# Kernel tuning notes

Hardware: AMD Instinct MI355X
Metric: run time of the kernel (lower is better)

## Reference

```python
"""Two layers of a hybrid decoder trunk with parallel head groups (Hymba-style).

Each layer:
  h = h + W_o concat[ A(xn), B(xn), C(xn) ],  xn = RMSNorm(h)
     A: chunked causal spatial-gating MLP (gMLP SGU, 128-position chunks, 4 heads x 128)
     B: short gated convolution  B * conv3(C * x)      (4 channel groups x 128)
     C: gated DeltaNet, short conv on q/k/v, per-head decay, chunked (8 heads x 128)
  h = h + W2 relu(W1 RMSNorm(h))^2                   (squared-ReLU MLP, 4*D)
  h = h + (p[i] W_pp) * sigmoid(RMSNorm(h) W_pg)     (per-layer input embedding)
final RMSNorm.

Inputs: x (BATCH, SEQ, D_MODEL), p (DEPTH, BATCH, SEQ, 256), per-layer weights stacked on a
leading DEPTH axis. Output: (BATCH, SEQ, D_MODEL).
"""
import math
import jax, jax.numpy as jnp
from jax import lax
import numpy as np

D_MODEL = 2048
BATCH = 4
SEQ = 4096
DEPTH = 2

PLE_DIM = 256
SG_HEADS = 4
SG_HEAD_DIM = 128
SG_WIDTH = SG_HEADS * SG_HEAD_DIM
SG_CHUNK = 128
SC_GROUPS = 4
SC_GROUP_DIM = 128
SC_WIDTH = SC_GROUPS * SC_GROUP_DIM
SC_KERNEL = 3
GDN_HEADS = 8
GDN_HEAD_DIM = 128
GDN_WIDTH = GDN_HEADS * GDN_HEAD_DIM
GDN_CONV = 4
GDN_CHUNK = 64

MIX_WIDTH = SG_WIDTH + SC_WIDTH + GDN_WIDTH
D_FF = 4 * D_MODEL
EPS = 1e-6

IN_SIZES = (2 * SG_WIDTH, 3 * SC_WIDTH, 3 * GDN_WIDTH, GDN_WIDTH, GDN_HEADS, GDN_HEADS)
IN_COLS = int(sum(IN_SIZES))
IN_SPLITS = [int(s) for s in np.cumsum(IN_SIZES)[:-1]]


def rmsnorm(x, g):
    x32 = x.astype(jnp.float32)
    y = x32 * lax.rsqrt(jnp.mean(x32 * x32, axis=-1, keepdims=True) + EPS)
    return (y * g).astype(x.dtype)


def group_rmsnorm(x, g, n_groups):
    shp = x.shape
    xg = x.reshape(shp[:-1] + (n_groups, shp[-1] // n_groups))
    y = rmsnorm(xg, g.reshape(n_groups, shp[-1] // n_groups))
    return y.reshape(shp)


def layernorm(x, g, b):
    x32 = x.astype(jnp.float32)
    mu = jnp.mean(x32, axis=-1, keepdims=True)
    var = jnp.mean(jnp.square(x32 - mu), axis=-1, keepdims=True)
    return ((x32 - mu) * lax.rsqrt(var + EPS) * g + b).astype(x.dtype)


def causal_dwconv(x, w):
    K = w.shape[0]
    S = x.shape[1]
    xp = jnp.pad(x, ((0, 0), (K - 1, 0), (0, 0)))
    y = xp[:, 0:S] * w[0]
    for j in range(1, K):
        y = y + xp[:, j:j + S] * w[j]
    return y


def spatial_gating(u, v, ln_g, ln_b, w_s, b_s):
    Bsz, S, _ = v.shape
    nc = S // SG_CHUNK
    vh = v.reshape(Bsz, nc, SG_CHUNK, SG_HEADS, SG_HEAD_DIM)
    vh = layernorm(vh, ln_g.reshape(SG_HEADS, SG_HEAD_DIM), ln_b.reshape(SG_HEADS, SG_HEAD_DIM))
    w_causal = jnp.tril(w_s)
    f = jnp.einsum('hts,bnshd->bnthd', w_causal, vh) + jnp.transpose(b_s)[None, None, :, :, None]
    return u * f.reshape(Bsz, S, SG_WIDTH)


def gated_delta_chunked(q, k, v, g, beta):
    """Gated delta rule S_t = a_t S_{t-1} (I - b_t k_t k_t^T) + b_t k_t v_t^T, o_t = S_t^T q_t.
    q, k: (B, S, H, Dk) l2-normalised; v: (B, S, H, Dv); g: (B, S, H) log decay; beta: (B, S, H).
    Computed in float32 with WY chunks of GDN_CHUNK. Returns (B, S, H, Dv)."""
    Bsz, S, H, Dk = q.shape
    Dv = v.shape[-1]
    L = GDN_CHUNK
    nc = S // L

    def chunk4(t):
        return t.reshape(Bsz, nc, L, H, t.shape[-1]).transpose(0, 3, 1, 2, 4)

    def chunk3(t):
        return t.reshape(Bsz, nc, L, H).transpose(0, 3, 1, 2)

    q = chunk4(q.astype(jnp.float32)) * (Dk ** -0.5)
    k = chunk4(k.astype(jnp.float32))
    v = chunk4(v.astype(jnp.float32))
    gc = jnp.cumsum(chunk3(g.astype(jnp.float32)), axis=-1)
    beta = chunk3(beta.astype(jnp.float32))

    incl = jnp.tril(jnp.ones((L, L), dtype=bool))
    strict = jnp.tril(jnp.ones((L, L), dtype=bool), -1)
    diff = gc[..., :, None] - gc[..., None, :]
    decay_incl = jnp.where(incl, jnp.exp(jnp.where(incl, diff, 0.0)), 0.0)
    decay_strict = jnp.where(strict, decay_incl, 0.0)

    kb = k * beta[..., None]
    vb = v * beta[..., None]
    A = jnp.einsum('bhnid,bhnjd->bhnij', kb, k) * decay_strict
    eye = jnp.eye(L, dtype=jnp.float32)
    rhs = jnp.concatenate([vb, kb * jnp.exp(gc)[..., None]], axis=-1)
    sol = lax.linalg.triangular_solve(A + eye, rhs, left_side=True, lower=True,
                                      transpose_a=False, conjugate_a=False, unit_diagonal=True)
    value, kcd = sol[..., :Dv], sol[..., Dv:]

    intra = jnp.einsum('bhnid,bhnjd->bhnij', q, k) * decay_incl
    q_exp = q * jnp.exp(gc)[..., None]
    k_tail = k * jnp.exp(gc[..., -1:] - gc)[..., None]
    g_last = jnp.exp(gc[..., -1])

    def step(state, inp):
        qe, kc, val, intra_c, kt, gl = inp
        v_new = val - jnp.einsum('bhld,bhdv->bhlv', kc, state)
        o = jnp.einsum('bhld,bhdv->bhlv', qe, state) + jnp.einsum('bhij,bhjv->bhiv', intra_c, v_new)
        state = state * gl[..., None, None] + jnp.einsum('bhld,bhlv->bhdv', kt, v_new)
        return state, o

    xs = (jnp.moveaxis(q_exp, 2, 0), jnp.moveaxis(kcd, 2, 0), jnp.moveaxis(value, 2, 0),
          jnp.moveaxis(intra, 2, 0), jnp.moveaxis(k_tail, 2, 0), jnp.moveaxis(g_last, 2, 0))
    s0 = jnp.zeros((Bsz, H, Dk, Dv), jnp.float32)
    _, o = lax.scan(step, s0, xs)
    return o.transpose(1, 0, 3, 2, 4).reshape(Bsz, S, H, Dv)


def l2norm(x):
    x32 = x.astype(jnp.float32)
    return x32 * lax.rsqrt(jnp.sum(x32 * x32, axis=-1, keepdims=True) + EPS)


def hybrid_layer(h, p_i, norm_mix, w_in, sg_ln_g, sg_ln_b, sg_w, sg_b, sc_conv, gdn_conv,
                 gdn_a_log, gdn_dt_bias, gdn_norm, out_norm_a, out_norm_b, w_o, norm_ffn,
                 w_ff1, w_ff2, norm_ple, w_ple_gate, w_ple_proj):
    Bsz, S, _ = h.shape
    xn = rmsnorm(h, norm_mix)
    proj = xn @ w_in
    sg_uv, sc_bcx, gdn_qkv, gdn_z, gdn_a, gdn_b = jnp.split(proj, IN_SPLITS, axis=-1)

    u, v = jnp.split(jax.nn.gelu(sg_uv), 2, axis=-1)
    ya = spatial_gating(u, v, sg_ln_g, sg_ln_b, sg_w, sg_b)
    ya = group_rmsnorm(ya, out_norm_a, SG_HEADS)

    gb, gc_, xin = jnp.split(sc_bcx, 3, axis=-1)
    yb = gb * causal_dwconv(gc_ * xin, sc_conv)
    yb = group_rmsnorm(yb, out_norm_b, SC_GROUPS)

    qkv = jax.nn.silu(causal_dwconv(gdn_qkv, gdn_conv))
    q, k, vv = jnp.split(qkv, 3, axis=-1)
    q = l2norm(q.reshape(Bsz, S, GDN_HEADS, GDN_HEAD_DIM))
    k = l2norm(k.reshape(Bsz, S, GDN_HEADS, GDN_HEAD_DIM))
    vv = vv.reshape(Bsz, S, GDN_HEADS, GDN_HEAD_DIM)
    g = -jnp.exp(gdn_a_log.astype(jnp.float32)) * jax.nn.softplus(
        gdn_a.astype(jnp.float32) + gdn_dt_bias.astype(jnp.float32))
    beta = jax.nn.sigmoid(gdn_b.astype(jnp.float32))
    o = gated_delta_chunked(q, k, vv, g, beta)
    z = gdn_z.reshape(Bsz, S, GDN_HEADS, GDN_HEAD_DIM).astype(jnp.float32)
    yc = (rmsnorm(o, gdn_norm) * jax.nn.silu(z)).reshape(Bsz, S, GDN_WIDTH).astype(h.dtype)

    h = h + jnp.concatenate([ya, yb, yc], axis=-1) @ w_o

    hn = rmsnorm(h, norm_ffn)
    h = h + jnp.square(jax.nn.relu(hn @ w_ff1)) @ w_ff2

    hn = rmsnorm(h, norm_ple)
    h = h + (p_i @ w_ple_proj) * jax.nn.sigmoid(hn @ w_ple_gate)
    return h


def setup_inputs(seed: int = 0) -> dict:
    key = jax.random.key(seed)
    ks = jax.random.split(key, 24)

    def nrm(k, shape, scale):
        return jax.random.normal(k, shape, jnp.float32) * scale

    def gain(k, w):
        return 1.0 + nrm(k, (DEPTH, w), 0.02)

    dt = jnp.exp(jax.random.uniform(ks[11], (DEPTH, GDN_HEADS), jnp.float32,
                                    math.log(1e-3), math.log(1e-1)))
    return {
        "x": nrm(ks[0], (BATCH, SEQ, D_MODEL), 1.0),
        "p": nrm(ks[1], (DEPTH, BATCH, SEQ, PLE_DIM), 1.0),
        "norm_mix": gain(ks[2], D_MODEL),
        "w_in": nrm(ks[3], (DEPTH, D_MODEL, IN_COLS), D_MODEL ** -0.5),
        "sg_ln_g": gain(ks[4], SG_WIDTH),
        "sg_ln_b": nrm(ks[5], (DEPTH, SG_WIDTH), 0.02),
        "sg_w": nrm(ks[6], (DEPTH, SG_HEADS, SG_CHUNK, SG_CHUNK), 0.5 * SG_CHUNK ** -0.5),
        "sg_b": 1.0 + nrm(ks[7], (DEPTH, SG_HEADS, SG_CHUNK), 0.1),
        "sc_conv": nrm(ks[8], (DEPTH, SC_KERNEL, SC_WIDTH), SC_KERNEL ** -0.5),
        "gdn_conv": nrm(ks[9], (DEPTH, GDN_CONV, 3 * GDN_WIDTH), GDN_CONV ** -0.5),
        "gdn_a_log": jnp.log(jax.random.uniform(ks[10], (DEPTH, GDN_HEADS), jnp.float32, 1.0, 16.0)),
        "gdn_dt_bias": dt + jnp.log(-jnp.expm1(-dt)),
        "gdn_norm": gain(ks[12], GDN_HEAD_DIM),
        "out_norm_a": gain(ks[13], SG_WIDTH),
        "out_norm_b": gain(ks[14], SC_WIDTH),
        "w_o": nrm(ks[15], (DEPTH, MIX_WIDTH, D_MODEL), MIX_WIDTH ** -0.5),
        "norm_ffn": gain(ks[16], D_MODEL),
        "w_ff1": nrm(ks[17], (DEPTH, D_MODEL, D_FF), D_MODEL ** -0.5),
        "w_ff2": nrm(ks[18], (DEPTH, D_FF, D_MODEL), D_FF ** -0.5),
        "norm_ple": gain(ks[19], D_MODEL),
        "w_ple_gate": nrm(ks[20], (DEPTH, D_MODEL, D_MODEL), D_MODEL ** -0.5),
        "w_ple_proj": nrm(ks[21], (DEPTH, PLE_DIM, D_MODEL), PLE_DIM ** -0.5),
        "norm_final": 1.0 + nrm(ks[22], (D_MODEL,), 0.02),
    }


def reference(x, p, norm_mix, w_in, sg_ln_g, sg_ln_b, sg_w, sg_b, sc_conv, gdn_conv,
              gdn_a_log, gdn_dt_bias, gdn_norm, out_norm_a, out_norm_b, w_o, norm_ffn,
              w_ff1, w_ff2, norm_ple, w_ple_gate, w_ple_proj, norm_final):
    h = x
    for i in range(DEPTH):
        h = hybrid_layer(h, p[i], norm_mix[i], w_in[i], sg_ln_g[i], sg_ln_b[i], sg_w[i], sg_b[i],
                         sc_conv[i], gdn_conv[i], gdn_a_log[i], gdn_dt_bias[i], gdn_norm[i],
                         out_norm_a[i], out_norm_b[i], w_o[i], norm_ffn[i], w_ff1[i], w_ff2[i],
                         norm_ple[i], w_ple_gate[i], w_ple_proj[i])
    return rmsnorm(h, norm_final)
```

## Files before the change

### kernel.hip

```cpp
#include <hip/hip_runtime.h>
#include <hip/hip_cooperative_groups.h>
#include <cstdio>
#include <cstdint>
#include <cstddef>
namespace cg = cooperative_groups;

#ifndef MK_COOP
#define MK_COOP 1
#endif

#define LAS __attribute__((address_space(3)))
typedef unsigned short bf16_t;
typedef short bf16x8 __attribute__((ext_vector_type(8)));
typedef float f32x4 __attribute__((ext_vector_type(4)));
typedef float f32x2 __attribute__((ext_vector_type(2)));
typedef unsigned u32x4 __attribute__((ext_vector_type(4)));
typedef unsigned u32x2 __attribute__((ext_vector_type(2)));

namespace pg8 {
constexpr int BM = 256, BK = 64, HALF = 128, HTB = HALF * BK * 2, STAGE_BYTES = 8 * HTB, NXCD = 8, WGM = 8;
__host__ __device__ __forceinline__ int lds_byte(int r, int c) { const int st = (r >> 4) * 2 + (c >> 5), rr = r & 15, cc = c & 31, ob = rr * 64 + cc * 2; return st * 1024 + (ob ^ (((ob >> 9) & 1) << 5)); }
__host__ __device__ __forceinline__ void stage_rc(int b, int& R, int& C) { const int st = b / 1024, sb = b % 1024, swz = sb ^ (((sb >> 9) & 1) << 5); R = (st >> 1) * 16 + swz / 64; C = (st & 1) * 32 + (swz % 64) / 2; }
__host__ __device__ __forceinline__ int perm32(int rho) { const int n = rho >> 4, i = rho & 15; return 8 * (i >> 2) + 4 * n + (i & 3); }

// ... 133 lines not shown
__device__ __forceinline__ unsigned pk2(float lo, float hi) { return pg8::cvt_pk_bf16(lo, hi); }
__device__ __forceinline__ float bf2f(unsigned short v) { return __uint_as_float((unsigned)v << 16); }
__device__ __forceinline__ float bflo(unsigned w) { return __uint_as_float(w << 16); }
__device__ __forceinline__ float bfhi(unsigned w) { return __uint_as_float(w & 0xffff0000u); }
__device__ __forceinline__ float wave_sum(float v) {
#pragma unroll
    for (int o = 1; o < 64; o <<= 1) v += __shfl_xor(v, o);
    return v;
}
__device__ __forceinline__ float sigmoidf_(float x) { return 1.0f / (1.0f + __expf(-x)); }
__device__ __forceinline__ float gelu_tanh(float x) { const float y = 1.5957691216057308f * x * (1.0f + 0.044715f * x * x); return x / (1.0f + __expf(-y)); }
__device__ __forceinline__ bf16x8 pack8(const f32x4 a, const f32x4 b) {
    u32x4 w; w.x = pk2(a[0], a[1]); w.y = pk2(a[2], a[3]); w.z = pk2(b[0], b[1]); w.w = pk2(b[2], b[3]);
    return __builtin_bit_cast(bf16x8, w);
}
__host__ __device__ __forceinline__ int kperm(int d) { return (d & ~31) + 8 * ((d >> 2) & 3) + 4 * ((d >> 4) & 1) + (d & 3); }
#define LDS_WAIT() asm volatile("s_waitcnt lgkmcnt(0)" ::: "memory")
#define LBAR() do { asm volatile("s_waitcnt lgkmcnt(0)" ::: "memory"); __builtin_amdgcn_s_barrier(); asm volatile("" ::: "memory"); } while (0)

#define EPI_LOOP_BEGIN  _Pragma("unroll") for (int ai = 0; ai < 2; ++ai) _Pragma("unroll") for (int m = 0; m < 4; ++m) { const int row = u.pm * 256 + ai * 128 + wr * 64 + m * 16 + fr; \
                        _Pragma("unroll") for (int bj = 0; bj < 2; ++bj) { const int col = u.pn * 256 + bj * 128 + wc * 32 + 8 * fq; f32x4 v0 = acc[ai][bj][m][0], v1 = acc[ai][bj][m][1];
#define EPI_LOOP_END    } }
#define EPI_ARGS const f32x4 (&acc)[2][2][4][2], const pg8::Unit& u, int wr, int wc, int fr, int fq

struct EpiProj {
    bf16_t* P; float* AB;
    __device__ __forceinline__ void operator()(EPI_ARGS) const {
        if (u.pn < 26) {
            const bool act = u.pn < 4;
            EPI_LOOP_BEGIN
// ... 239 lines not shown
        }
        {
            const int d = t2 >> 1, kb2 = t2 & 1; const float glast = gcs[63];
#pragma unroll
            for (int k4 = 0; k4 < 4; ++k4) { float v[8];
#pragma unroll
                for (int e = 0; e < 8; ++e) { const int pos = 8 * k4 + e, qq = pos >> 3, jh = (pos >> 2) & 1, r = pos & 3; const int l = 32 * kb2 + 16 * jh + 4 * qq + r; v[e] = bf2f(Kb[l * 136 + d]) * __expf(glast - gcs[l]); }
                u32x4 o; o.x = pk2(v[0], v[1]); o.y = pk2(v[2], v[3]); o.z = pk2(v[4], v[5]); o.w = pk2(v[6], v[7]);
                *(u32x4*)(g_ktT + d * 64 + 32 * kb2 + 8 * k4) = o; }
        }
        if (t2 == 0) GL[item] = egc[63];
    }
    LBAR();
}

__device__ __forceinline__ void gdn_scan(LAS unsigned char* L, int bh, const unsigned char* GDN, const float* GL, const bf16_t* P, const float* gnorm, bf16_t* MIX, int tid) {
    const int h = bh & 7, b = bh >> 3;
    const int wave = tid >> 6, lane = tid & 63, q4 = lane >> 4, c15 = lane & 15;
    LAS unsigned char* Lq = L;
    LAS unsigned char* Lk = L + 17408;
    LAS unsigned char* Lt = L + 34816;
    LAS unsigned char* Li = L + 53248;
    LAS unsigned char* Lv = L + 62464;
    LAS float* Lo = (LAS float*)(L + 80896);
    f32x4 S[8];
#pragma unroll
    for (int T = 0; T < 8; ++T) S[T] = (f32x4){0.f, 0.f, 0.f, 0.f};
    u32x4 pf[9];
    const int c0 = tid, c1 = tid + 512;
    const int fl = tid >> 3, fpart = tid & 7;
    LAS float* Lg = (LAS float*)(L + 114688);
    if (tid < 128) Lg[tid] = gnorm[tid];
#define SCAN_LOAD(nn) do { const unsigned char* gb_ = GDN + (size_t)(bh * 64 + (nn)) * GDN_ITEM; \
        pf[0] = *(const u32x4*)(gb_ + c0 * 16); pf[1] = *(const u32x4*)(gb_ + c1 * 16); \
        pf[2] = *(const u32x4*)(gb_ + 16384 + c0 * 16); pf[3] = *(const u32x4*)(gb_ + 16384 + c1 * 16); \
        pf[4] = *(const u32x4*)(gb_ + 32768 + c0 * 16); pf[5] = *(const u32x4*)(gb_ + 32768 + c1 * 16); \
        pf[6] = *(const u32x4*)(gb_ + 65536 + c0 * 16); \
        pf[7] = *(const u32x4*)(gb_ + 49152 + c0 * 16); pf[8] = *(const u32x4*)(gb_ + 49152 + c1 * 16); } while (0)
#define SCAN_STORE() do { \
        *(LAS u32x4*)(Lq + (c0 >> 4) * 272 + (c0 & 15) * 16) = pf[0]; *(LAS u32x4*)(Lq + (c1 >> 4) * 272 + (c1 & 15) * 16) = pf[1]; \
        *(LAS u32x4*)(Lk + (c0 >> 4) * 272 + (c0 & 15) * 16) = pf[2]; *(LAS u32x4*)(Lk + (c1 >> 4) * 272 + (c1 & 15) * 16) = pf[3]; \
        *(LAS u32x4*)(Lt + (c0 >> 3) * 144 + (c0 & 7) * 16) = pf[4]; *(LAS u32x4*)(Lt + (c1 >> 3) * 144 + (c1 & 7) * 16) = pf[5]; \
        *(LAS u32x4*)(Li + (c0 >> 3) * 144 + (c0 & 7) * 16) = pf[6]; \
        *(LAS u32x4*)(Lv + (c0 >> 3) * 144 + (c0 & 7) * 16) = pf[7]; *(LAS u32x4*)(Lv + (c1 >> 3) * 144 + (c1 & 7) * 16) = pf[8]; } while (0)
    SCAN_LOAD(0); SCAN_STORE();
    float gl_next = GL[bh * 64];
    __syncthreads();
    for (int n = 0; n < 64; ++n) {
        const float gl = gl_next;
        if (n + 1 < 64) { SCAN_LOAD(n + 1); gl_next = GL[bh * 64 + n + 1]; }
        const size_t tok = (size_t)b * SEQL + n * 64 + fl;
        const u32x4 z0 = *(const u32x4*)(P + tok * PJ + C_Z + h * 128 + fpart * 16), z1 = *(const u32x4*)(P + tok * PJ + C_Z + h * 128 + fpart * 16 + 8);
        bf16x8 Sp[4];
#pragma unroll
        for (int kb = 0; kb < 4; ++kb) Sp[kb] = pack8(S[2 * kb], S[2 * kb + 1]);
        u32x2 vr[4];
#pragma unroll
        for (int t = 0; t < 4; ++t) vr[t] = *(const LAS u32x2*)(Lv + (16 * wave + c15) * 144 + (16 * t + 4 * q4) * 2);
        f32x4 pa[4], oo[4];
#pragma unroll
        for (int t = 0; t < 4; ++t) { pa[t] = (f32x4){0.f, 0.f, 0.f, 0.f}; oo[t] = (f32x4){0.f, 0.f, 0.f, 0.f}; }
#pragma unroll
        for (int hh = 0; hh < 2; ++hh) {
            bf16x8 fk[2][4], fq[2][4];
#pragma unroll
            for (int tt = 0; tt < 2; ++tt)
#pragma unroll
                for (int kb = 0; kb < 4; ++kb) { fk[tt][kb] = *(const LAS bf16x8*)(Lk + (16 * (2 * hh + tt) + c15) * 272 + (32 * kb + 8 * q4) * 2); fq[tt][kb] = *(const LAS bf16x8*)(Lq + (16 * (2 * hh + tt) + c15) * 272 + (32 * kb + 8 * q4) * 2); }
            __builtin_amdgcn_sched_barrier(0);
#pragma unroll
            for (int kb = 0; kb < 4; ++kb)
#pragma unroll
                for (int tt = 0; tt < 2; ++tt) { pa[2 * hh + tt] = __builtin_amdgcn_mfma_f32_16x16x32_bf16(fk[tt][kb], Sp[kb], pa[2 * hh + tt], 0, 0, 0); oo[2 * hh + tt] = __builtin_amdgcn_mfma_f32_16x16x32_bf16(fq[tt][kb], Sp[kb], oo[2 * hh + tt], 0, 0, 0); }
            __builtin_amdgcn_sched_barrier(0);
        }
        f32x4 Vn[4];
#pragma unroll
        for (int t = 0; t < 4; ++t) Vn[t] = (f32x4){bflo(vr[t].x), bfhi(vr[t].x), bflo(vr[t].y), bfhi(vr[t].y)} - pa[t];
        bf16x8 Vp[2];
        Vp[0] = pack8(Vn[0], Vn[1]); Vp[1] = pack8(Vn[2], Vn[3]);
        {
            bf16x8 fi[4][2], ft[4][2];
#pragma unroll
            for (int t = 0; t < 4; ++t)
#pragma unroll
                for (int kb = 0; kb < 2; ++kb) { fi[t][kb] = *(const LAS bf16x8*)(Li + (16 * t + c15) * 144 + (32 * kb + 8 * q4) * 2); ft[t][kb] = *(const LAS bf16x8*)(Lt + (16 * t + c15) * 144 + (32 * kb + 8 * q4) * 2); }
            __builtin_amdgcn_sched_barrier(0);
#pragma unroll
            for (int T = 0; T < 4; ++T) S[T] = S[T] * gl;
#pragma unroll
            for (int kb = 0; kb < 2; ++kb)
#pragma unroll
                for (int t = 0; t < 4; ++t) { oo[t] = __builtin_amdgcn_mfma_f32_16x16x32_bf16(fi[t][kb], Vp[kb], oo[t], 0, 0, 0); S[t] = __builtin_amdgcn_mfma_f32_16x16x32_bf16(ft[t][kb], Vp[kb], S[t], 0, 0, 0); }
            __builtin_amdgcn_sched_barrier(0);
        }
        {
            bf16x8 ft[4][2];
#pragma unroll
            for (int t = 0; t < 4; ++t)
#pragma unroll
                for (int kb = 0; kb < 2; ++kb) ft[t][kb] = *(const LAS bf16x8*)(Lt + (16 * (4 + t) + c15) * 144 + (32 * kb + 8 * q4) * 2);
#pragma unroll
            for (int t = 0; t < 4; ++t)
#pragma unroll
                for (int r = 0; r < 4; ++r) Lo[(16 * t + 4 * q4 + r) * 132 + 16 * wave + c15] = oo[t][r];
            __builtin_amdgcn_sched_barrier(0);
#pragma unroll
            for (int T = 4; T < 8; ++T) S[T] = S[T] * gl;
#pragma unroll
            for (int kb = 0; kb < 2; ++kb)
#pragma unroll
                for (int t = 0; t < 4; ++t) S[4 + t] = __builtin_amdgcn_mfma_f32_16x16x32_bf16(ft[t][kb], Vp[kb], S[4 + t], 0, 0, 0);
            __builtin_amdgcn_sched_barrier(0);
        }
        LBAR();
        {
            u32x4 zp0 = z0, zp1 = z1; asm volatile("" : "+v"(zp0), "+v"(zp1));
            f32x4 ov[4]; float ss = 0.f;
#pragma unroll
            for (int k = 0; k < 4; ++k) { ov[k] = *(const LAS f32x4*)(Lo + fl * 132 + fpart * 16 + 4 * k); ss += (ov[k][0] * ov[k][0] + ov[k][1] * ov[k][1]) + (ov[k][2] * ov[k][2] + ov[k][3] * ov[k][3]); }
            ss += __shfl_xor(ss, 1); ss += __shfl_xor(ss, 2); ss += __shfl_xor(ss, 4);
            const float rstd = 1.0f / sqrtf(ss * (1.0f / 128.f) + EPSF);
            float zz[16] = {bflo(zp0.x), bfhi(zp0.x), bflo(zp0.y), bfhi(zp0.y), bflo(zp0.z), bfhi(zp0.z), bflo(zp0.w), bfhi(zp0.w), bflo(zp1.x), bfhi(zp1.x), bflo(zp1.y), bfhi(zp1.y), bflo(zp1.z), bfhi(zp1.z), bflo(zp1.w), bfhi(zp1.w)};
            float res[16];
#pragma unroll
            for (int k = 0; k < 4; ++k) { const f32x4 gq = *(const LAS f32x4*)(Lg + fpart * 16 + 4 * k);
#pragma unroll
                for (int e = 0; e < 4; ++e) { const float z = zz[4 * k + e]; res[4 * k + e] = ov[k][e] * rstd * gq[e] * (z * __builtin_amdgcn_rcpf(1.0f + __expf(-z))); } }
            u32x4 w0, w1; w0.x = pk2(res[0], res[1]); w0.y = pk2(res[2], res[3]); w0.z = pk2(res[4], res[5]); w0.w = pk2(res[6], res[7]);
            w1.x = pk2(res[8], res[9]); w1.y = pk2(res[10], res[11]); w1.z = pk2(res[12], res[13]); w1.w = pk2(res[14], res[15]);
            *(u32x4*)(MIX + tok * DM + 1024 + h * 128 + fpart * 16) = w0; *(u32x4*)(MIX + tok * DM + 1024 + h * 128 + fpart * 16 + 8) = w1;
        }
        if (n + 1 < 64) SCAN_STORE();
        LBAR();
    }
#undef SCAN_LOAD
#undef SCAN_STORE
}

__device__ __forceinline__ void sgu_item(LAS unsigned char* L, int item, const bf16_t* P, const float* sgw, const float* sgb, const float* lng, const float* lnb, const float* ona, bf16_t* MIX, int tid) {
    const int h = item & 3, n = (item >> 2) & 31, b = item >> 7;
    const size_t tok0 = (size_t)b * SEQL + n * 128;
    const int wave = tid >> 6, lane = tid & 63, q4 = lane >> 4, c15 = lane & 15;
    LAS bf16_t* Wl = (LAS bf16_t*)L;
    LAS bf16_t* Vt = (LAS bf16_t*)(L + 34816);
    {
        const int t = tid >> 2, s0 = (tid & 3) * 32; const float* wr = sgw + (size_t)h * 16384 + t * 128 + s0;
#pragma unroll
        for (int k = 0; k < 4; ++k) { const f32x4 a = *(const f32x4*)(wr + 8 * k), c = *(const f32x4*)(wr + 8 * k + 4); float v[8] = {a[0], a[1], a[2], a[3], c[0], c[1], c[2], c[3]};
#pragma unroll
            for (int e = 0; e < 8; ++e) v[e] = (s0 + 8 * k + e <= t) ? v[e] : 0.f;
            u32x4 o; o.x = pk2(v[0], v[1]); o.y = pk2(v[2], v[3]); o.z = pk2(v[4], v[5]); o.w = pk2(v[6], v[7]);
// ... 29 lines not shown
        float ss[4] = {0.f, 0.f, 0.f, 0.f};
#pragma unroll
        for (int r = 0; r < 4; ++r) { const int t = 16 * wave + 4 * q4 + r; const float bias = sgb[h * 128 + t]; const bf16_t* ur = P + (tok0 + t) * PJ + C_U + h * 128 + c15;
#pragma unroll
            for (int tj = 0; tj < 8; ++tj) { const float uu = bf2f(ur[16 * tj]); const float y = uu * (D[tj][r] + bias); D[tj][r] = y; ss[r] += y * y; } }
#pragma unroll
        for (int r = 0; r < 4; ++r) { float s = ss[r]; s += __shfl_xor(s, 1); s += __shfl_xor(s, 2); s += __shfl_xor(s, 4); s += __shfl_xor(s, 8); ss[r] = 1.0f / sqrtf(s * (1.0f / 128.f) + EPSF); }
#pragma unroll
        for (int r = 0; r < 4; ++r) { const int t = 16 * wave + 4 * q4 + r; bf16_t* orow = MIX + (tok0 + t) * DM + h * 128 + c15;
#pragma unroll
            for (int tj = 0; tj < 8; ++tj) orow[16 * tj] = (bf16_t)(pk2(D[tj][r] * ss[r] * ona[h * 128 + 16 * tj + c15], 0.f) & 0xffffu); }
    }
    __syncthreads();
}

__device__ __forceinline__ void unpack8(const u32x4 w, float (&v)[8]) { v[0] = bflo(w.x); v[1] = bfhi(w.x); v[2] = bflo(w.y); v[3] = bfhi(w.y); v[4] = bflo(w.z); v[5] = bfhi(w.z); v[6] = bflo(w.w); v[7] = bfhi(w.w); }
__device__ __forceinline__ void shortconv_token(int tok, const bf16_t* P, const float* scw, const float* onb, bf16_t* MIX, int lane) {
    const int c = lane * 8, pos = tok & (SEQL - 1);
    const bf16_t* row = P + (size_t)tok * PJ;
    float gb[8], acc[8];
    unpack8(*(const u32x4*)(row + C_GB + c), gb);
#pragma unroll
    for (int e = 0; e < 8; ++e) acc[e] = 0.f;
#pragma unroll
    for (int j = 0; j < 3; ++j) {
        const int back = 2 - j;
        if (pos - back >= 0) { float g[8], xi[8]; const bf16_t* r2 = row - (size_t)back * PJ;
            unpack8(*(const u32x4*)(r2 + C_GC + c), g); unpack8(*(const u32x4*)(r2 + C_XI + c), xi);
            const f32x4 w0 = *(const f32x4*)(scw + j * 512 + c), w1 = *(const f32x4*)(scw + j * 512 + c + 4);
#pragma unroll
            for (int e = 0; e < 4; ++e) { acc[e] += w0[e] * (g[e] * xi[e]); acc[4 + e] += w1[e] * (g[4 + e] * xi[4 + e]); } }
// ... 59 lines not shown
            const unsigned tg = og / nx;
            if (og + 1u == (tg + 1u) * nx) xb_add(&bar[XB_TOPGEN], 1u);
            else XB_SPIN(xb_ld(&bar[XB_TOPGEN]) == tg, bar);
            __builtin_amdgcn_fence(__ATOMIC_ACQUIRE, "agent");
            xb_add(&bar[XB_XGEN(b.x)], 1u);
            asm volatile("s_waitcnt vmcnt(0)" ::: "memory");
        } else {
            XB_SPIN(xb_ld(&bar[XB_XGEN(b.x)]) == gen, bar);
            __builtin_amdgcn_fence(__ATOMIC_ACQUIRE, "agent");
            asm volatile("s_waitcnt vmcnt(0)" ::: "memory");
        }
    }
    __syncthreads();
}
constexpr size_t WS_BAR = 1048576 + 65536;
constexpr int LDS_MISC = 131072 + 320;

typedef const char __attribute__((address_space(4))) kchar_t;
#define KARG(field) (*(decltype(Args::field) const __attribute__((address_space(4)))*)(kp + offsetof(Args, field)))
#define MYTID() (wave0 * 64 + (int)__builtin_amdgcn_mbcnt_hi(~0u, __builtin_amdgcn_mbcnt_lo(~0u, 0u)))
#define PHASE_BEGIN int tid = MYTID(); asm volatile("" : "+v"(tid)); const int lane = tid & 63, wave = __builtin_amdgcn_readfirstlane(tid >> 6); \
    const int G = gridDim.x, bx = blockIdx.x, gw = bx * NWAVES + wave, NGW = G * NWAVES; (void)lane; (void)gw; (void)NGW; \
    kchar_t* kp = (kchar_t*)__builtin_amdgcn_kernarg_segment_ptr(); asm volatile("" : "+s"(kp)); \
    unsigned char* ws = KARG(ws); (void)ws; int l = lsel; asm volatile("" : "+s"(l));
#define WSP(T, off) ((T*)(ws + (off)))
__global__ void __launch_bounds__(NTHREADS, 2) hybrid_fwd(Args a) {
    extern __shared__ __attribute__((aligned(16))) unsigned char lds_raw[];
    LAS unsigned char* L = (LAS unsigned char*)lds_raw;
    const int lo = a.ph_lo, hi = a.ph_hi, coop = a.coop;
    const int wave0 = __builtin_amdgcn_readfirstlane(threadIdx.x >> 6);
    { const int t0 = MYTID(); if (t0 < 8) ((LAS unsigned*)(L + LDS_MISC))[t0] = 0u; }
    __syncthreads();
    XcdBarrier xbar; xbar.bar = (unsigned*)(a.ws + WS_BAR); xbar.x = 0; xbar.st = nullptr;
    if (coop) xbar = xcd_barrier_post((unsigned*)(a.ws + WS_BAR), (volatile LAS unsigned*)(L + LDS_MISC), MYTID());
    bool first_seam = true;
#ifndef PH_MASK
#define PH_MASK 0xFFFFu
#endif
#define IN(k) (((PH_MASK >> ((k) >= 20 ? 10 : (k) % 10)) & 1u) && lo <= (k) && (k) < hi)
#ifndef PROBE_DUP
#define PROBE_DUP 0u
#endif
#define NREP(k) (1 + (int)((PROBE_DUP >> (k)) & 1u))
#ifndef PROBE_SYNC
#define PROBE_SYNC 1
#endif
#define SEAM() do { if (coop) { for (int s_ = 0; s_ < PROBE_SYNC; ++s_) { if (first_seam) { cg::this_grid().sync(); first_seam = false; } else xcd_barrier(xbar, MYTID()); } } else __syncthreads(); } while (0)

#pragma unroll 1
    for (int lsel = 0; lsel < 2; ++lsel) {
        const int pb = lsel * 10;
        if (IN(pb + 0)) for (int rep_ = 0; rep_ < NREP(0); ++rep_) { if (rep_) __syncthreads();
            PHASE_BEGIN
            LAS float* scr = (LAS float*)(L + wave * 16384);
            constexpr int I_IN = 32 * (INP / 32), I_O = 32 * 64, I_1 = 32 * 256, I_2 = 128 * 64, I_G = 32 * 64, I_P = 4 * 64;
            constexpr int NITEMS = I_IN + I_O + I_1 + I_2 + I_G + I_P;
            for (int it = gw; it < NITEMS; it += NGW) {
                int r = it;
                if (r < I_IN) { transpose_item(KARG(w_in) + (size_t)l * DM * INC, DM, INC, INP, WSP(bf16_t, WS_WIN), scr, r, lane); continue; } r -= I_IN;
                if (r < I_O) { transpose_item(KARG(w_o) + (size_t)l * DM * DM, DM, DM, DM, WSP(bf16_t, WS_WO), scr, r, lane); continue; } r -= I_O;
                if (r < I_1) { transpose_item(KARG(w_ff1) + (size_t)l * DM * FFD, DM, FFD, FFD, WSP(bf16_t, WS_W1), scr, r, lane); continue; } r -= I_1;
// ... 12 lines not shown
        if (IN(pb + 1)) for (int rep_ = 0; rep_ < NREP(1); ++rep_) { if (rep_) __syncthreads();
            PHASE_BEGIN
            pg8::Gemm g{WSP(bf16_t, WS_XN), WSP(bf16_t, WS_WIN), TOK, INP, DM}; pg8::StaticOrder S; S.init(TOK, INP, G, bx);
            EpiProj E{WSP(bf16_t, WS_BIG), WSP(float, WS_AB)};
            pg8::gemm_phase<EpiProj>(L, g, S, E, tid);
        }
        if (IN(pb + 1) && IN(pb + 2)) SEAM();
        if (IN(pb + 2)) for (int rep_ = 0; rep_ < NREP(2); ++rep_) { if (rep_) __syncthreads();
            PHASE_BEGIN
            for (int it = bx; it < 2048; it += G)
                gdn_chunk_item(L, it, WSP(bf16_t, WS_BIG), WSP(float, WS_AB), KARG(gdn_conv) + (size_t)l * 4 * 3072, KARG(gdn_a_log) + l * 8, KARG(gdn_dt_bias) + l * 8, ws + WS_GDN, WSP(float, WS_GL), tid);
        }
        if (IN(pb + 2) && IN(pb + 3)) SEAM();
        if (IN(pb + 3)) for (int rep_ = 0; rep_ < NREP(3); ++rep_) { if (rep_) __syncthreads();
            PHASE_BEGIN
            const int nscan = (G > 32) ? 32 : 0;
            if (bx < nscan) {
                gdn_scan(L, bx, ws + WS_GDN, WSP(float, WS_GL), WSP(bf16_t, WS_BIG), KARG(gdn_norm) + l * 128, WSP(bf16_t, WS_XN), tid);
            } else {
                if (nscan == 0) { for (int bh = bx; bh < 32; bh += G) gdn_scan(L, bh, ws + WS_GDN, WSP(float, WS_GL), WSP(bf16_t, WS_BIG), KARG(gdn_norm) + l * 128, WSP(bf16_t, WS_XN), tid); }
                const int rb = bx - nscan, RG = G - nscan;
                for (int it = rb; it < 512; it += RG)
                    sgu_item(L, it, WSP(bf16_t, WS_BIG), KARG(sg_w) + (size_t)l * 4 * 16384, KARG(sg_b) + l * 512, KARG(sg_ln_g) + l * 512, KARG(sg_ln_b) + l * 512, KARG(out_norm_a) + l * 512, WSP(bf16_t, WS_XN), tid);
                for (int tk = rb * NWAVES + wave; tk < TOK; tk += RG * NWAVES)
                    shortconv_token(tk, WSP(bf16_t, WS_BIG), KARG(sc_conv) + l * 3 * 512, KARG(out_norm_b) + l * 512, WSP(bf16_t, WS_XN), lane);
            }
        }
        if (IN(pb + 3) && IN(pb + 4)) SEAM();
        if (IN(pb + 4)) for (int rep_ = 0; rep_ < NREP(4); ++rep_) { if (rep_) __syncthreads();
            PHASE_BEGIN
            pg8::Gemm g{WSP(bf16_t, WS_XN), WSP(bf16_t, WS_WO), TOK, DM, DM}; pg8::StaticOrder S; S.init(TOK, DM, G, bx);
            const float* hsrc = (l == 0) ? KARG(x) : (const float*)KARG(out);
            EpiRes E{hsrc, KARG(out)};
            pg8::gemm_phase<EpiRes>(L, g, S, E, tid);
        }
        if (IN(pb + 4) && IN(pb + 5)) SEAM();
        if (IN(pb + 5)) for (int rep_ = 0; rep_ < NREP(5); ++rep_) { if (rep_) __syncthreads();
            PHASE_BEGIN
            for (int m = gw; m < TOK; m += NGW) rms_row_bf16(KARG(out) + (size_t)m * DM, KARG(norm_ffn) + l * DM, WSP(bf16_t, WS_XN) + (size_t)m * DM, lane);
        }
        if (IN(pb + 5) && IN(pb + 6)) SEAM();
        if (IN(pb + 6)) for (int rep_ = 0; rep_ < NREP(6); ++rep_) { if (rep_) __syncthreads();
            PHASE_BEGIN
            pg8::Gemm g{WSP(bf16_t, WS_XN), WSP(bf16_t, WS_W1), TOK, FFD, DM}; pg8::StaticOrder S; S.init(TOK, FFD, G, bx);
            EpiRelu2 E{WSP(bf16_t, WS_BIG)};
            pg8::gemm_phase<EpiRelu2>(L, g, S, E, tid);
        }
        if (IN(pb + 6) && IN(pb + 7)) SEAM();
        if (IN(pb + 7)) for (int rep_ = 0; rep_ < NREP(7); ++rep_) { if (rep_) __syncthreads();
            PHASE_BEGIN
            pg8::Gemm g{WSP(bf16_t, WS_BIG), WSP(bf16_t, WS_W2), TOK, DM, FFD}; pg8::StaticOrder S; S.init(TOK, DM, G, bx);
            EpiRes E{KARG(out), KARG(out)};
            pg8::gemm_phase<EpiRes>(L, g, S, E, tid);
        }
        if (IN(pb + 7) && IN(pb + 8)) SEAM();
        if (IN(pb + 8)) for (int rep_ = 0; rep_ < NREP(8); ++rep_) {
            PHASE_BEGIN
            for (int m = gw; m < TOK; m += NGW) rms_row_bf16(KARG(out) + (size_t)m * DM, KARG(norm_ple) + l * DM, WSP(bf16_t, WS_XN) + (size_t)m * DM, lane);
        }
        if (IN(pb + 8)) for (int rep_ = 0; rep_ < NREP(10); ++rep_) {
            __syncthreads();
            PHASE_BEGIN
            pg8::Gemm g{WSP(bf16_t, WS_P16), WSP(bf16_t, WS_WP), TOK, DM, PLE}; pg8::StaticOrder S; S.init(TOK, DM, G, bx);
            EpiPlain E{WSP(bf16_t, WS_BIG)};
            pg8::gemm_phase<EpiPlain>(L, g, S, E, tid);
        }
        if (IN(pb + 8) && IN(pb + 9)) SEAM();
        if (IN(pb + 9)) for (int rep_ = 0; rep_ < NREP(9); ++rep_) { if (rep_) __syncthreads();
            PHASE_BEGIN
// ... 46 lines not shown
```

Before: 4.735 ms.

## Split GDN scan over value halves with double-buffered LDS and separate finalize phase

The gated DeltaNet chunked scan now runs 64 work items instead of 32, each block handling half of the value dimension for one batch-head. Only four waves do the MFMA work, and LDS holds two staging buffers so the next chunk's store overlaps compute. The scan writes raw outputs to the workspace, and a new grid-wide phase applies the gated RMSNorm and writes the mix buffer. This doubles the parallelism on the serial scan critical path but adds an extra grid barrier, a global round trip for the scan output, duplicated q/k loads per half, and larger LDS use that may lower occupancy.

```diff
diff --git a/kernel.hip b/kernel.hip
--- a/kernel.hip
+++ b/kernel.hip
@@ -171,6 +171,7 @@
     u32x4 w; w.x = pk2(a[0], a[1]); w.y = pk2(a[2], a[3]); w.z = pk2(b[0], b[1]); w.w = pk2(b[2], b[3]);
     return __builtin_bit_cast(bf16x8, w);
 }
+__device__ __forceinline__ void unpack8(const u32x4 w, float (&v)[8]) { v[0] = bflo(w.x); v[1] = bfhi(w.x); v[2] = bflo(w.y); v[3] = bfhi(w.y); v[4] = bflo(w.z); v[5] = bfhi(w.z); v[6] = bflo(w.w); v[7] = bfhi(w.w); }
 __host__ __device__ __forceinline__ int kperm(int d) { return (d & ~31) + 8 * ((d >> 2) & 3) + 4 * ((d >> 4) & 1) + (d & 3); }
 #define LDS_WAIT() asm volatile("s_waitcnt lgkmcnt(0)" ::: "memory")
 #define LBAR() do { asm volatile("s_waitcnt lgkmcnt(0)" ::: "memory"); __builtin_amdgcn_s_barrier(); asm volatile("" ::: "memory"); } while (0)
@@ -440,128 +441,124 @@
     LBAR();
 }
 
-__device__ __forceinline__ void gdn_scan(LAS unsigned char* L, int bh, const unsigned char* GDN, const float* GL, const bf16_t* P, const float* gnorm, bf16_t* MIX, int tid) {
-    const int h = bh & 7, b = bh >> 3;
+__device__ __forceinline__ void gdn_scan(LAS unsigned char* L, int id, const unsigned char* GDN, const float* GL, bf16_t* P, int tid) {
+    const int bh = id >> 1, half = id & 1, h = bh & 7, b = bh >> 3;
     const int wave = tid >> 6, lane = tid & 63, q4 = lane >> 4, c15 = lane & 15;
-    LAS unsigned char* Lq = L;
-    LAS unsigned char* Lk = L + 17408;
-    LAS unsigned char* Lt = L + 34816;
-    LAS unsigned char* Li = L + 53248;
-    LAS unsigned char* Lv = L + 62464;
-    LAS float* Lo = (LAS float*)(L + 80896);
+    constexpr int BUF = 71680;
     f32x4 S[8];
 #pragma unroll
     for (int T = 0; T < 8; ++T) S[T] = (f32x4){0.f, 0.f, 0.f, 0.f};
-    u32x4 pf[9];
+    u32x4 pf[8];
     const int c0 = tid, c1 = tid + 512;
-    const int fl = tid >> 3, fpart = tid & 7;
-    LAS float* Lg = (LAS float*)(L + 114688);
-    if (tid < 128) Lg[tid] = gnorm[tid];
 #define SCAN_LOAD(nn) do { const unsigned char* gb_ = GDN + (size_t)(bh * 64 + (nn)) * GDN_ITEM; \
         pf[0] = *(const u32x4*)(gb_ + c0 * 16); pf[1] = *(const u32x4*)(gb_ + c1 * 16); \
         pf[2] = *(const u32x4*)(gb_ + 16384 + c0 * 16); pf[3] = *(const u32x4*)(gb_ + 16384 + c1 * 16); \
         pf[4] = *(const u32x4*)(gb_ + 32768 + c0 * 16); pf[5] = *(const u32x4*)(gb_ + 32768 + c1 * 16); \
         pf[6] = *(const u32x4*)(gb_ + 65536 + c0 * 16); \
-        pf[7] = *(const u32x4*)(gb_ + 49152 + c0 * 16); pf[8] = *(const u32x4*)(gb_ + 49152 + c1 * 16); } while (0)
-#define SCAN_STORE() do { \
-        *(LAS u32x4*)(Lq + (c0 >> 4) * 272 + (c0 & 15) * 16) = pf[0]; *(LAS u32x4*)(Lq + (c1 >> 4) * 272 + (c1 & 15) * 16) = pf[1]; \
-        *(LAS u32x4*)(Lk + (c0 >> 4) * 272 + (c0 & 15) * 16) = pf[2]; *(LAS u32x4*)(Lk + (c1 >> 4) * 272 + (c1 & 15) * 16) = pf[3]; \
-        *(LAS u32x4*)(Lt + (c0 >> 3) * 144 + (c0 & 7) * 16) = pf[4]; *(LAS u32x4*)(Lt + (c1 >> 3) * 144 + (c1 & 7) * 16) = pf[5]; \
-        *(LAS u32x4*)(Li + (c0 >> 3) * 144 + (c0 & 7) * 16) = pf[6]; \
-        *(LAS u32x4*)(Lv + (c0 >> 3) * 144 + (c0 & 7) * 16) = pf[7]; *(LAS u32x4*)(Lv + (c1 >> 3) * 144 + (c1 & 7) * 16) = pf[8]; } while (0)
-    SCAN_LOAD(0); SCAN_STORE();
+        pf[7] = *(const u32x4*)(gb_ + 49152 + half * 8192 + c0 * 16); } while (0)
+#define SCAN_STORE(LB) do { \
+        *(LAS u32x4*)((LB) + (c0 >> 4) * 272 + (c0 & 15) * 16) = pf[0]; *(LAS u32x4*)((LB) + (c1 >> 4) * 272 + (c1 & 15) * 16) = pf[1]; \
+        *(LAS u32x4*)((LB) + 17408 + (c0 >> 4) * 272 + (c0 & 15) * 16) = pf[2]; *(LAS u32x4*)((LB) + 17408 + (c1 >> 4) * 272 + (c1 & 15) * 16) = pf[3]; \
+        *(LAS u32x4*)((LB) + 34816 + (c0 >> 3) * 144 + (c0 & 7) * 16) = pf[4]; *(LAS u32x4*)((LB) + 34816 + (c1 >> 3) * 144 + (c1 & 7) * 16) = pf[5]; \
+        *(LAS u32x4*)((LB) + 53248 + (c0 >> 3) * 144 + (c0 & 7) * 16) = pf[6]; \
+        *(LAS u32x4*)((LB) + 62464 + (c0 >> 3) * 144 + (c0 & 7) * 16) = pf[7]; } while (0)
+    SCAN_LOAD(0); SCAN_STORE(L);
     float gl_next = GL[bh * 64];
     __syncthreads();
     for (int n = 0; n < 64; ++n) {
         const float gl = gl_next;
         if (n + 1 < 64) { SCAN_LOAD(n + 1); gl_next = GL[bh * 64 + n + 1]; }
-        const size_t tok = (size_t)b * SEQL + n * 64 + fl;
-        const u32x4 z0 = *(const u32x4*)(P + tok * PJ + C_Z + h * 128 + fpart * 16), z1 = *(const u32x4*)(P + tok * PJ + C_Z + h * 128 + fpart * 16 + 8);
-        bf16x8 Sp[4];
-#pragma unroll
-        for (int kb = 0; kb < 4; ++kb) Sp[kb] = pack8(S[2 * kb], S[2 * kb + 1]);
-        u32x2 vr[4];
-#pragma unroll
-        for (int t = 0; t < 4; ++t) vr[t] = *(const LAS u32x2*)(Lv + (16 * wave + c15) * 144 + (16 * t + 4 * q4) * 2);
-        f32x4 pa[4], oo[4];
-#pragma unroll
-        for (int t = 0; t < 4; ++t) { pa[t] = (f32x4){0.f, 0.f, 0.f, 0.f}; oo[t] = (f32x4){0.f, 0.f, 0.f, 0.f}; }
-#pragma unroll
-        for (int hh = 0; hh < 2; ++hh) {
-            bf16x8 fk[2][4], fq[2][4];
-#pragma unroll
-            for (int tt = 0; tt < 2; ++tt)
-#pragma unroll
-                for (int kb = 0; kb < 4; ++kb) { fk[tt][kb] = *(const LAS bf16x8*)(Lk + (16 * (2 * hh + tt) + c15) * 272 + (32 * kb + 8 * q4) * 2); fq[tt][kb] = *(const LAS bf16x8*)(Lq + (16 * (2 * hh + tt) + c15) * 272 + (32 * kb + 8 * q4) * 2); }
-            __builtin_amdgcn_sched_barrier(0);
-#pragma unroll
-            for (int kb = 0; kb < 4; ++kb)
-#pragma unroll
-                for (int tt = 0; tt < 2; ++tt) { pa[2 * hh + tt] = __builtin_amdgcn_mfma_f32_16x16x32_bf16(fk[tt][kb], Sp[kb], pa[2 * hh + tt], 0, 0, 0); oo[2 * hh + tt] = __builtin_amdgcn_mfma_f32_16x16x32_bf16(fq[tt][kb], Sp[kb], oo[2 * hh + tt], 0, 0, 0); }
-            __builtin_amdgcn_sched_barrier(0);
-        }
-        f32x4 Vn[4];
-#pragma unroll
-        for (int t = 0; t < 4; ++t) Vn[t] = (f32x4){bflo(vr[t].x), bfhi(vr[t].x), bflo(vr[t].y), bfhi(vr[t].y)} - pa[t];
-        bf16x8 Vp[2];
-        Vp[0] = pack8(Vn[0], Vn[1]); Vp[1] = pack8(Vn[2], Vn[3]);
-        {
-            bf16x8 fi[4][2], ft[4][2];
-#pragma unroll
-            for (int t = 0; t < 4; ++t)
-#pragma unroll
-                for (int kb = 0; kb < 2; ++kb) { fi[t][kb] = *(const LAS bf16x8*)(Li + (16 * t + c15) * 144 + (32 * kb + 8 * q4) * 2); ft[t][kb] = *(const LAS bf16x8*)(Lt + (16 * t + c15) * 144 + (32 * kb + 8 * q4) * 2); }
-            __builtin_amdgcn_sched_barrier(0);
-#pragma unroll
-            for (int T = 0; T < 4; ++T) S[T] = S[T] * gl;
-#pragma unroll
-            for (int kb = 0; kb < 2; ++kb)
-#pragma unroll
-                for (int t = 0; t < 4; ++t) { oo[t] = __builtin_amdgcn_mfma_f32_16x16x32_bf16(fi[t][kb], Vp[kb], oo[t], 0, 0, 0); S[t] = __builtin_amdgcn_mfma_f32_16x16x32_bf16(ft[t][kb], Vp[kb], S[t], 0, 0, 0); }
-            __builtin_amdgcn_sched_barrier(0);
-        }
-        {
-            bf16x8 ft[4][2];
-#pragma unroll
-            for (int t = 0; t < 4; ++t)
-#pragma unroll
-                for (int kb = 0; kb < 2; ++kb) ft[t][kb] = *(const LAS bf16x8*)(Lt + (16 * (4 + t) + c15) * 144 + (32 * kb + 8 * q4) * 2);
-#pragma unroll
-            for (int t = 0; t < 4; ++t)
-#pragma unroll
-                for (int r = 0; r < 4; ++r) Lo[(16 * t + 4 * q4 + r) * 132 + 16 * wave + c15] = oo[t][r];
-            __builtin_amdgcn_sched_barrier(0);
-#pragma unroll
-            for (int T = 4; T < 8; ++T) S[T] = S[T] * gl;
-#pragma unroll
-            for (int kb = 0; kb < 2; ++kb)
-#pragma unroll
-                for (int t = 0; t < 4; ++t) S[4 + t] = __builtin_amdgcn_mfma_f32_16x16x32_bf16(ft[t][kb], Vp[kb], S[4 + t], 0, 0, 0);
-            __builtin_amdgcn_sched_barrier(0);
-        }
-        LBAR();
-        {
-            u32x4 zp0 = z0, zp1 = z1; asm volatile("" : "+v"(zp0), "+v"(zp1));
-            f32x4 ov[4]; float ss = 0.f;
-#pragma unroll
-            for (int k = 0; k < 4; ++k) { ov[k] = *(const LAS f32x4*)(Lo + fl * 132 + fpart * 16 + 4 * k); ss += (ov[k][0] * ov[k][0] + ov[k][1] * ov[k][1]) + (ov[k][2] * ov[k][2] + ov[k][3] * ov[k][3]); }
-            ss += __shfl_xor(ss, 1); ss += __shfl_xor(ss, 2); ss += __shfl_xor(ss, 4);
-            const float rstd = 1.0f / sqrtf(ss * (1.0f / 128.f) + EPSF);
-            float zz[16] = {bflo(zp0.x), bfhi(zp0.x), bflo(zp0.y), bfhi(zp0.y), bflo(zp0.z), bfhi(zp0.z), bflo(zp0.w), bfhi(zp0.w), bflo(zp1.x), bfhi(zp1.x), bflo(zp1.y), bfhi(zp1.y), bflo(zp1.z), bfhi(zp1.z), bflo(zp1.w), bfhi(zp1.w)};
-            float res[16];
-#pragma unroll
-            for (int k = 0; k < 4; ++k) { const f32x4 gq = *(const LAS f32x4*)(Lg + fpart * 16 + 4 * k);
-#pragma unroll
-                for (int e = 0; e < 4; ++e) { const float z = zz[4 * k + e]; res[4 * k + e] = ov[k][e] * rstd * gq[e] * (z * __builtin_amdgcn_rcpf(1.0f + __expf(-z))); } }
-            u32x4 w0, w1; w0.x = pk2(res[0], res[1]); w0.y = pk2(res[2], res[3]); w0.z = pk2(res[4], res[5]); w0.w = pk2(res[6], res[7]);
-            w1.x = pk2(res[8], res[9]); w1.y = pk2(res[10], res[11]); w1.z = pk2(res[12], res[13]); w1.w = pk2(res[14], res[15]);
-            *(u32x4*)(MIX + tok * DM + 1024 + h * 128 + fpart * 16) = w0; *(u32x4*)(MIX + tok * DM + 1024 + h * 128 + fpart * 16 + 8) = w1;
-        }
-        if (n + 1 < 64) SCAN_STORE();
+        LAS unsigned char* LB = L + (n & 1) * BUF;
+        if (wave < 4) {
+            LAS unsigned char* Lq = LB; LAS unsigned char* Lk = LB + 17408; LAS unsigned char* Lt = LB + 34816; LAS unsigned char* Li = LB + 53248; LAS unsigned char* Lv = LB + 62464;
+            bf16x8 Sp[4];
+#pragma unroll
+            for (int kb = 0; kb < 4; ++kb) Sp[kb] = pack8(S[2 * kb], S[2 * kb + 1]);
+            u32x2 vr[4];
+#pragma unroll
+            for (int t = 0; t < 4; ++t) vr[t] = *(const LAS u32x2*)(Lv + (16 * wave + c15) * 144 + (16 * t + 4 * q4) * 2);
+            f32x4 pa[4], oo[4];
+#pragma unroll
+            for (int t = 0; t < 4; ++t) { pa[t] = (f32x4){0.f, 0.f, 0.f, 0.f}; oo[t] = (f32x4){0.f, 0.f, 0.f, 0.f}; }
+#pragma unroll
+            for (int hh = 0; hh < 2; ++hh) {
+                bf16x8 fk[2][4], fq[2][4];
+#pragma unroll
+                for (int tt = 0; tt < 2; ++tt)
+#pragma unroll
+                    for (int kb = 0; kb < 4; ++kb) { fk[tt][kb] = *(const LAS bf16x8*)(Lk + (16 * (2 * hh + tt) + c15) * 272 + (32 * kb + 8 * q4) * 2); fq[tt][kb] = *(const LAS bf16x8*)(Lq + (16 * (2 * hh + tt) + c15) * 272 + (32 * kb + 8 * q4) * 2); }
+                __builtin_amdgcn_sched_barrier(0);
+#pragma unroll
+                for (int kb = 0; kb < 4; ++kb)
+#pragma unroll
+                    for (int tt = 0; tt < 2; ++tt) { pa[2 * hh + tt] = __builtin_amdgcn_mfma_f32_16x16x32_bf16(fk[tt][kb], Sp[kb], pa[2 * hh + tt], 0, 0, 0); oo[2 * hh + tt] = __builtin_amdgcn_mfma_f32_16x16x32_bf16(fq[tt][kb], Sp[kb], oo[2 * hh + tt], 0, 0, 0); }
+                __builtin_amdgcn_sched_barrier(0);
+            }
+            f32x4 Vn[4];
+#pragma unroll
+            for (int t = 0; t < 4; ++t) Vn[t] = (f32x4){bflo(vr[t].x), bfhi(vr[t].x), bflo(vr[t].y), bfhi(vr[t].y)} - pa[t];
+            bf16x8 Vp[2];
+            Vp[0] = pack8(Vn[0], Vn[1]); Vp[1] = pack8(Vn[2], Vn[3]);
+            {
+                bf16x8 fi[4][2], ft[4][2];
+#pragma unroll
+                for (int t = 0; t < 4; ++t)
+#pragma unroll
+                    for (int kb = 0; kb < 2; ++kb) { fi[t][kb] = *(const LAS bf16x8*)(Li + (16 * t + c15) * 144 + (32 * kb + 8 * q4) * 2); ft[t][kb] = *(const LAS bf16x8*)(Lt + (16 * t + c15) * 144 + (32 * kb + 8 * q4) * 2); }
+                __builtin_amdgcn_sched_barrier(0);
+#pragma unroll
+                for (int T = 0; T < 4; ++T) S[T] = S[T] * gl;
+#pragma unroll
+                for (int kb = 0; kb < 2; ++kb)
+#pragma unroll
+                    for (int t = 0; t < 4; ++t) { oo[t] = __builtin_amdgcn_mfma_f32_16x16x32_bf16(fi[t][kb], Vp[kb], oo[t], 0, 0, 0); S[t] = __builtin_amdgcn_mfma_f32_16x16x32_bf16(ft[t][kb], Vp[kb], S[t], 0, 0, 0); }
+                __builtin_amdgcn_sched_barrier(0);
+            }
+            {
+                bf16x8 ft[4][2];
+#pragma unroll
+                for (int t = 0; t < 4; ++t)
+#pragma unroll
+                    for (int kb = 0; kb < 2; ++kb) ft[t][kb] = *(const LAS bf16x8*)(Lt + (16 * (4 + t) + c15) * 144 + (32 * kb + 8 * q4) * 2);
+                __builtin_amdgcn_sched_barrier(0);
+#pragma unroll
+                for (int T = 4; T < 8; ++T) S[T] = S[T] * gl;
+#pragma unroll
+                for (int kb = 0; kb < 2; ++kb)
+#pragma unroll
+                    for (int t = 0; t < 4; ++t) S[4 + t] = __builtin_amdgcn_mfma_f32_16x16x32_bf16(ft[t][kb], Vp[kb], S[4 + t], 0, 0, 0);
+                __builtin_amdgcn_sched_barrier(0);
+            }
+            {
+                bf16_t* ob = P + ((size_t)b * SEQL + n * 64) * PJ + C_Q + h * 128 + half * 64 + 16 * wave + c15;
+#pragma unroll
+                for (int t = 0; t < 4; ++t)
+#pragma unroll
+                    for (int r = 0; r < 4; ++r) ob[(size_t)(16 * t + 4 * q4 + r) * PJ] = (bf16_t)(pk2(oo[t][r], 0.f) & 0xffffu);
+            }
+        }
+        if (n + 1 < 64) { LAS unsigned char* LN = L + ((n + 1) & 1) * BUF; SCAN_STORE(LN); }
         LBAR();
     }
 #undef SCAN_LOAD
 #undef SCAN_STORE
+}
+__device__ __forceinline__ void gdn_finalize(int item, const bf16_t* P, const float* gnorm, bf16_t* MIX, int lane) {
+    const int tok = item >> 1, hq = item & 1, c = hq * 512 + lane * 8;
+    float o[8], z[8];
+    unpack8(*(const u32x4*)(P + (size_t)tok * PJ + C_Q + c), o);
+    unpack8(*(const u32x4*)(P + (size_t)tok * PJ + C_Z + c), z);
+    float ss = 0.f;
+#pragma unroll
+    for (int e = 0; e < 8; ++e) ss += o[e] * o[e];
+    ss += __shfl_xor(ss, 1); ss += __shfl_xor(ss, 2); ss += __shfl_xor(ss, 4); ss += __shfl_xor(ss, 8);
+    const float rstd = 1.0f / sqrtf(ss * (1.0f / 128.f) + EPSF);
+    const f32x4 g0 = *(const f32x4*)(gnorm + (c & 127)), g1 = *(const f32x4*)(gnorm + (c & 127) + 4);
+    float r[8];
+#pragma unroll
+    for (int e = 0; e < 8; ++e) { const float gg = e < 4 ? g0[e & 3] : g1[e & 3]; r[e] = o[e] * rstd * gg * (z[e] * __builtin_amdgcn_rcpf(1.0f + __expf(-z[e]))); }
+    u32x4 w; w.x = pk2(r[0], r[1]); w.y = pk2(r[2], r[3]); w.z = pk2(r[4], r[5]); w.w = pk2(r[6], r[7]);
+    *(u32x4*)(MIX + (size_t)tok * DM + 1024 + c) = w;
 }
 
 __device__ __forceinline__ void sgu_item(LAS unsigned char* L, int item, const bf16_t* P, const float* sgw, const float* sgb, const float* lng, const float* lnb, const float* ona, bf16_t* MIX, int tid) {
@@ -621,7 +618,6 @@
     __syncthreads();
 }
 
-__device__ __forceinline__ void unpack8(const u32x4 w, float (&v)[8]) { v[0] = bflo(w.x); v[1] = bfhi(w.x); v[2] = bflo(w.y); v[3] = bfhi(w.y); v[4] = bflo(w.z); v[5] = bfhi(w.z); v[6] = bflo(w.w); v[7] = bfhi(w.w); }
 __device__ __forceinline__ void shortconv_token(int tok, const bf16_t* P, const float* scw, const float* onb, bf16_t* MIX, int lane) {
     const int c = lane * 8, pos = tok & (SEQL - 1);
     const bf16_t* row = P + (size_t)tok * PJ;
@@ -711,7 +707,7 @@
     __syncthreads();
 }
 constexpr size_t WS_BAR = 1048576 + 65536;
-constexpr int LDS_MISC = 131072 + 320;
+constexpr int LDS_MISC = 147456 - 64;
 
 typedef const char __attribute__((address_space(4))) kchar_t;
 #define KARG(field) (*(decltype(Args::field) const __attribute__((address_space(4)))*)(kp + offsetof(Args, field)))
@@ -742,6 +738,7 @@
 #ifndef PROBE_SYNC
 #define PROBE_SYNC 1
 #endif
+#define SEAM_ALWAYS() SEAM()
 #define SEAM() do { if (coop) { for (int s_ = 0; s_ < PROBE_SYNC; ++s_) { if (first_seam) { cg::this_grid().sync(); first_seam = false; } else xcd_barrier(xbar, MYTID()); } } else __syncthreads(); } while (0)
 
 #pragma unroll 1
@@ -784,11 +781,11 @@
         if (IN(pb + 2) && IN(pb + 3)) SEAM();
         if (IN(pb + 3)) for (int rep_ = 0; rep_ < NREP(3); ++rep_) { if (rep_) __syncthreads();
             PHASE_BEGIN
-            const int nscan = (G > 32) ? 32 : 0;
+            const int nscan = (G > 64) ? 64 : 0;
             if (bx < nscan) {
-                gdn_scan(L, bx, ws + WS_GDN, WSP(float, WS_GL), WSP(bf16_t, WS_BIG), KARG(gdn_norm) + l * 128, WSP(bf16_t, WS_XN), tid);
+                gdn_scan(L, bx, ws + WS_GDN, WSP(float, WS_GL), WSP(bf16_t, WS_BIG), tid);
             } else {
-                if (nscan == 0) { for (int bh = bx; bh < 32; bh += G) gdn_scan(L, bh, ws + WS_GDN, WSP(float, WS_GL), WSP(bf16_t, WS_BIG), KARG(gdn_norm) + l * 128, WSP(bf16_t, WS_XN), tid); }
+                if (nscan == 0) { for (int id = bx; id < 64; id += G) { gdn_scan(L, id, ws + WS_GDN, WSP(float, WS_GL), WSP(bf16_t, WS_BIG), tid); __syncthreads(); } }
                 const int rb = bx - nscan, RG = G - nscan;
                 for (int it = rb; it < 512; it += RG)
                     sgu_item(L, it, WSP(bf16_t, WS_BIG), KARG(sg_w) + (size_t)l * 4 * 16384, KARG(sg_b) + l * 512, KARG(sg_ln_g) + l * 512, KARG(sg_ln_b) + l * 512, KARG(out_norm_a) + l * 512, WSP(bf16_t, WS_XN), tid);
@@ -796,6 +793,11 @@
                     shortconv_token(tk, WSP(bf16_t, WS_BIG), KARG(sc_conv) + l * 3 * 512, KARG(out_norm_b) + l * 512, WSP(bf16_t, WS_XN), lane);
             }
         }
+        if (IN(pb + 3)) SEAM_ALWAYS();
+        if (IN(pb + 3)) {
+            PHASE_BEGIN
+            for (int it = gw; it < TOK * 2; it += NGW) gdn_finalize(it, WSP(bf16_t, WS_BIG), KARG(gdn_norm) + l * 128, WSP(bf16_t, WS_XN), lane);
+        }
         if (IN(pb + 3) && IN(pb + 4)) SEAM();
         if (IN(pb + 4)) for (int rep_ = 0; rep_ < NREP(4); ++rep_) { if (rep_) __syncthreads();
             PHASE_BEGIN
@@ -804,6 +806,12 @@
             EpiRes E{hsrc, KARG(out)};
             pg8::gemm_phase<EpiRes>(L, g, S, E, tid);
         }
+#if defined(PROBE_X) && (PROBE_X & 2)
+        if (IN(pb + 4)) { __syncthreads(); PHASE_BEGIN
+            pg8::Gemm g{WSP(bf16_t, WS_XN), WSP(bf16_t, WS_WO), TOK, DM, DM}; pg8::StaticOrder S; S.init(TOK, DM, G, bx);
+            EpiPlain E{WSP(bf16_t, WS_BIG)};
+            pg8::gemm_phase<EpiPlain>(L, g, S, E, tid); }
+#endif
         if (IN(pb + 4) && IN(pb + 5)) SEAM();
         if (IN(pb + 5)) for (int rep_ = 0; rep_ < NREP(5); ++rep_) { if (rep_) __syncthreads();
             PHASE_BEGIN
@@ -823,6 +831,12 @@
             EpiRes E{KARG(out), KARG(out)};
             pg8::gemm_phase<EpiRes>(L, g, S, E, tid);
         }
+#if defined(PROBE_X) && (PROBE_X & 1)
+        if (IN(pb + 7)) { __syncthreads(); PHASE_BEGIN
+            pg8::Gemm g{WSP(bf16_t, WS_BIG), WSP(bf16_t, WS_W2), TOK, DM, FFD}; pg8::StaticOrder S; S.init(TOK, DM, G, bx);
+            EpiPlain E{WSP(bf16_t, WS_XN)};
+            pg8::gemm_phase<EpiPlain>(L, g, S, E, tid); }
+#endif
         if (IN(pb + 7) && IN(pb + 8)) SEAM();
         if (IN(pb + 8)) for (int rep_ = 0; rep_ < NREP(8); ++rep_) {
             PHASE_BEGIN
```

Result: no change. 4.657 ms (-1.6%).
